# Optimization experiments

Measured on AMD Instinct MI355X. Metric: run time of the kernel, lower is better.

## Reference

```python
"""Hybrid streaming-encoder residual block: parallel token mixers with sigmoid-gated merge.

One trunk layer, repeated DEPTH times. All token mixers are chunk-causal (CHUNK = 64).
Each layer:
  adaLN modulation from the per-sequence conditioning vector c gives shift/scale/gate
  for the token-mixing sub-layer and the channel-mixing sub-layer.
  Token-mixing sub-layer on u = x*(1+scale)+shift:
    one combined input projection, columns partitioned into
      mixer A (LFM2-style short gated conv): B, C, h  -> y_A = B * causal_dwconv3(C * h)
      mixer B (DSA sparse attention): q, k, v (GQA, NoPE) + lightning indexer q_idx, k_idx, w_idx;
               each query keeps top-k keys by the indexer score among chunk-causal keys and
               attends over the gathered keys only
      branch gates g_A, g_B (per channel, from u)
    merged = sigmoid(g_A) * (y_A W_A) + sigmoid(g_B) * (y_B W_B); out = merged W_o
    x <- LayerNorm(alpha * x + (1 + gate) * out)             (DeepNorm post-norm)
  Channel-mixing sub-layer (ConvFFN gated MLP):
    [a, b] = u W_up; a = causal_dwconv3(a); y = (gelu(a) * b) W_down
    x <- LayerNorm(alpha * x + (1 + gate) * y)
Inputs: x (BATCH, SEQ, D_MODEL), c (BATCH, D_MODEL), per-layer weights stacked on a leading DEPTH axis.
Output: (BATCH, SEQ, D_MODEL).
"""
import jax, jax.numpy as jnp
from jax import lax
import numpy as np

D_MODEL = 2048
BATCH = 2
SEQ = 4096
DEPTH = 1

CHUNK = 64
CONV_W = 3
D_CONV = D_MODEL
N_HEADS = 16
N_KV_HEADS = 4
HEAD_DIM = 128
GROUP = N_HEADS // N_KV_HEADS
D_ATTN = N_HEADS * HEAD_DIM
D_KV = N_KV_HEADS * HEAD_DIM
IDX_HEADS = 16
IDX_DIM = 64
IDX_W_SCALE = (IDX_HEADS * IDX_DIM) ** -0.5
TOPK_MAX = 256
Q_BLOCK = 128
D_FF = 5632
ALPHA = (2.0 * DEPTH) ** 0.25
BETA = (8.0 * DEPTH) ** -0.25
LN_EPS = 1e-5
N_MOD = 6

_IN_SIZES = (D_CONV, D_CONV, D_CONV,
             D_ATTN, D_KV, D_KV,
             IDX_HEADS * IDX_DIM, IDX_DIM, IDX_HEADS,
             D_MODEL, D_MODEL)
D_IN = sum(_IN_SIZES)


def layer_norm(x, g, b):
    xf = x.astype(jnp.float32)
    mu = jnp.mean(xf, axis=-1, keepdims=True)
    var = jnp.mean(jnp.square(xf - mu), axis=-1, keepdims=True)
    y = (xf - mu) * lax.rsqrt(var + LN_EPS)
    return (y * g.astype(jnp.float32) + b.astype(jnp.float32)).astype(x.dtype)


def causal_dwconv(h, w):
    S = h.shape[1]
    hp = jnp.pad(h, ((0, 0), (CONV_W - 1, 0), (0, 0)))
    out = hp[:, 0:S] * w[0]
    for j in range(1, CONV_W):
        out = out + hp[:, j:j + S] * w[j]
    return out


def dsa_attention(q, k, v, q_idx, k_idx, w_idx):
    B, S = q.shape[0], q.shape[1]
    topk = min(TOPK_MAX, S // 4)
    nblk = S // Q_BLOCK
    key_pos = jnp.arange(S)
    f32 = jnp.float32
    k_idx32 = k_idx.astype(f32)

    def to_blocks(a):
        return jnp.swapaxes(a.reshape((B, nblk, Q_BLOCK) + a.shape[2:]), 0, 1)

    def block_fn(args):
        blk, qb, qib, wb = args
        q_pos = blk * Q_BLOCK + jnp.arange(Q_BLOCK)
        limit = (q_pos // CHUNK + 1) * CHUNK
        admissible = key_pos[None, :] < limit[:, None]
        dots = jnp.einsum('bqhd,bsd->bqhs', qib.astype(f32), k_idx32)
        score = jnp.einsum('bqh,bqhs->bqs', wb.astype(f32), jax.nn.relu(dots))
        score = jnp.where(admissible[None], score, -jnp.inf)
        _, sel = lax.top_k(score, topk)
        valid = sel < limit[None, :, None]
        ks = jax.vmap(lambda kb, ib: kb[ib])(k, sel)
        vs = jax.vmap(lambda vb, ib: vb[ib])(v, sel)
        qg = qb.reshape(B, Q_BLOCK, N_KV_HEADS, GROUP, HEAD_DIM)
        logits = jnp.einsum('bqngd,bqknd->bqngk', qg.astype(f32), ks.astype(f32)) * (HEAD_DIM ** -0.5)
        logits = jnp.where(valid[:, :, None, None, :], logits, -jnp.inf)
        p = jax.nn.softmax(logits, axis=-1)
        o = jnp.einsum('bqngk,bqknd->bqngd', p, vs.astype(f32))
        return o.reshape(B, Q_BLOCK, D_ATTN).astype(q.dtype)

    out = lax.map(block_fn, (jnp.arange(nblk), to_blocks(q), to_blocks(q_idx), to_blocks(w_idx)))
    return jnp.swapaxes(out, 0, 1).reshape(B, S, D_ATTN)


def setup_inputs(seed: int = 0) -> dict:
    key = jax.random.key(seed)
    ks = jax.random.split(key, 20)
    f32 = jnp.float32
    L = DEPTH

    def nrm(k, shape, scale):
        return jax.random.normal(k, shape, f32) * scale

    return {
        "x": nrm(ks[0], (BATCH, SEQ, D_MODEL), 1.0),
        "c": nrm(ks[1], (BATCH, D_MODEL), 1.0),
        "w_cond": nrm(ks[2], (L, D_MODEL, N_MOD * D_MODEL), 0.2 * D_MODEL ** -0.5),
        "b_cond": nrm(ks[3], (L, N_MOD * D_MODEL), 0.01),
        "w_in": nrm(ks[4], (L, D_MODEL, D_IN), D_MODEL ** -0.5),
        "conv_a": nrm(ks[5], (L, CONV_W, D_CONV), CONV_W ** -0.5),
        "idx_kn_g": 1.0 + nrm(ks[6], (L, IDX_DIM), 0.02),
        "idx_kn_b": nrm(ks[7], (L, IDX_DIM), 0.02),
        "w_a": nrm(ks[8], (L, D_CONV, D_MODEL), D_CONV ** -0.5),
        "w_b": nrm(ks[9], (L, D_ATTN, D_MODEL), D_ATTN ** -0.5),
        "w_o": nrm(ks[10], (L, D_MODEL, D_MODEL), BETA * D_MODEL ** -0.5),
        "ln1_g": 1.0 + nrm(ks[11], (L, D_MODEL), 0.02),
        "ln1_b": nrm(ks[12], (L, D_MODEL), 0.02),
        "w_up": nrm(ks[13], (L, D_MODEL, 2 * D_FF), D_MODEL ** -0.5),
        "conv_f": nrm(ks[14], (L, CONV_W, D_FF), CONV_W ** -0.5),
        "w_down": nrm(ks[15], (L, D_FF, D_MODEL), BETA * D_FF ** -0.5),
        "ln2_g": 1.0 + nrm(ks[16], (L, D_MODEL), 0.02),
        "ln2_b": nrm(ks[17], (L, D_MODEL), 0.02),
    }


def reference(x, c, w_cond, b_cond, w_in, conv_a, idx_kn_g, idx_kn_b, w_a, w_b, w_o,
              ln1_g, ln1_b, w_up, conv_f, w_down, ln2_g, ln2_b):
    B, S, D = x.shape
    offsets = [int(o) for o in np.cumsum(_IN_SIZES)[:-1]]
    c_act = jax.nn.silu(c)
    for l in range(DEPTH):
        mod = (jnp.einsum('bd,de->be', c_act, w_cond[l]) + b_cond[l])[:, None, :]
        sh_m, sc_m, g_m, sh_f, sc_f, g_f = jnp.split(mod, N_MOD, axis=-1)

        u = x * (1.0 + sc_m) + sh_m
        proj = jnp.einsum('bsd,de->bse', u, w_in[l])
        cb, cc, ch, q, k, v, qi, ki, wi, ga, gb = jnp.split(proj, offsets, axis=-1)

        y_a = cb * causal_dwconv(cc * ch, conv_a[l])

        ki = layer_norm(ki, idx_kn_g[l], idx_kn_b[l])
        y_b = dsa_attention(q.reshape(B, S, N_HEADS, HEAD_DIM),
                            k.reshape(B, S, N_KV_HEADS, HEAD_DIM),
                            v.reshape(B, S, N_KV_HEADS, HEAD_DIM),
                            qi.reshape(B, S, IDX_HEADS, IDX_DIM),
                            ki,
                            wi * IDX_W_SCALE)

        merged = (jax.nn.sigmoid(ga) * jnp.einsum('bsc,cd->bsd', y_a, w_a[l])
                  + jax.nn.sigmoid(gb) * jnp.einsum('bsc,cd->bsd', y_b, w_b[l]))
        mix_out = jnp.einsum('bsd,de->bse', merged, w_o[l])
        x = layer_norm(ALPHA * x + (1.0 + g_m) * mix_out, ln1_g[l], ln1_b[l])

        u = x * (1.0 + sc_f) + sh_f
        h_act, h_gate = jnp.split(jnp.einsum('bsd,df->bsf', u, w_up[l]), 2, axis=-1)
        h_act = causal_dwconv(h_act, conv_f[l])
        y = jnp.einsum('bsf,fd->bsd', jax.nn.gelu(h_act) * h_gate, w_down[l])
        x = layer_norm(ALPHA * x + (1.0 + g_f) * y, ln2_g[l], ln2_b[l])
    return x
```

## Files before the change

### kernel.hip

```cpp
#include <hip/hip_runtime.h>
#include <hip/hip_cooperative_groups.h>
#include <cstdio>
namespace cg = cooperative_groups;

#define LAS __attribute__((address_space(3)))
typedef unsigned short bf16_t;
typedef short bf16x8 __attribute__((ext_vector_type(8)));
typedef float f32x4 __attribute__((ext_vector_type(4)));
typedef float f32x16 __attribute__((ext_vector_type(16)));
typedef unsigned u32x4 __attribute__((ext_vector_type(4)));
typedef unsigned u32x2 __attribute__((ext_vector_type(2)));

#ifndef REP_P0
#define REP_P0 1
#endif
#ifndef REP_P1
#define REP_P1 1
#endif
#ifndef REP_P4
#define REP_P4 1
#endif
#ifndef REP_P4B
#define REP_P4B 1
#endif
// ... 8 lines not shown
constexpr int NWAVES = 8, NTHR = 512;
constexpr int LDS_BYTES = 147456;

constexpr size_t al256(size_t x) { return (x + 255) & ~(size_t)255; }
constexpr size_t WS_PART = 1u << 20;
constexpr size_t WS_MOD  = WS_PART + al256((size_t)8 * 2 * NMOD * 4);
constexpr size_t ACT     = (size_t)MT * DM * 2;
constexpr size_t WS_WA   = WS_MOD + al256((size_t)2 * NMOD * 4);
constexpr size_t WS_WB   = WS_WA + (size_t)DM * DM * 2;
constexpr size_t WS_WO   = WS_WB + (size_t)DM * DM * 2;
constexpr size_t WS_WUP  = WS_WO + (size_t)DM * DM * 2;
constexpr size_t WS_WD   = WS_WUP + (size_t)2 * DFF * DM * 2;
constexpr size_t WS_WIN  = WS_WD + (size_t)DM * DFF * 2;
constexpr size_t WS_U    = WS_WIN + (size_t)NPROJ * DM * 2;
constexpr size_t WS_CC   = WS_U + ACT;
constexpr size_t WS_CH   = WS_CC + ACT;
constexpr size_t WS_CB   = WS_CH + ACT;
constexpr size_t WS_Q    = WS_CB + ACT;
constexpr size_t WS_GA   = WS_Q + ACT;
constexpr size_t WS_GB   = WS_GA + ACT;
constexpr size_t WS_K    = WS_GB + ACT;
constexpr size_t WS_V    = WS_K + (size_t)MT * 512 * 2;
constexpr size_t WS_VT   = WS_V + (size_t)MT * 512 * 2;
constexpr size_t WS_QI   = WS_VT + (size_t)MT * 512 * 2;
constexpr size_t WS_KW   = WS_QI + (size_t)MT * 1024 * 2;
constexpr size_t WS_KIB  = WS_KW + (size_t)MT * 256 * 2;
constexpr size_t WS_WIF  = WS_KIB + (size_t)MT * 64 * 2;
constexpr size_t WS_MASK = WS_WIF + (size_t)MT * 16 * 4;
constexpr size_t WS_END  = WS_MASK + (size_t)MT * 64 * 8;
constexpr size_t WS_SCB  = WS_WIN;
constexpr size_t WS_Z    = WS_CC;
constexpr size_t WS_HA   = WS_CC;
constexpr size_t WS_HG   = WS_CC + (size_t)MT * DFF * 2;
constexpr size_t WS_Z2   = WS_CC;
static_assert(WS_HG + (size_t)MT * DFF * 2 <= WS_K, "up-proj overlay fits in the proj region");
static_assert(WS_SCB + (size_t)MT * SEQ * 4 <= WS_CB, "score buffer fits in WIN|U|CC|CH");

__device__ __forceinline__ unsigned cvt_pk_bf16(float lo, float hi) { unsigned r; asm volatile("v_cvt_pk_bf16_f32 %0, %1, %2" : "=v"(r) : "v"(lo), "v"(hi)); return r; }
__device__ __forceinline__ float bflo(unsigned w) { return __uint_as_float(w << 16); }
__device__ __forceinline__ float bfhi(unsigned w) { return __uint_as_float(w & 0xffff0000u); }
__device__ __forceinline__ float sigmoidf_(float g) { return __builtin_amdgcn_rcpf(1.0f + __expf(-g)); }
__device__ __forceinline__ float wave_sum(float v) {
#pragma unroll
    for (int o = 1; o < 64; o <<= 1) v += __shfl_xor(v, o);
    return v;
}

namespace pg8 {
constexpr int BM = 256, BK = 64, HALF = 128, HTB = HALF * BK * 2, STAGE_BYTES = 8 * HTB, NXCD = 8, WGM = 8;
__host__ __device__ __forceinline__ int lds_byte(int r, int c) { const int st = (r >> 4) * 2 + (c >> 5), rr = r & 15, cc = c & 31, ob = rr * 64 + cc * 2; return st * 1024 + (ob ^ (((ob >> 9) & 1) << 5)); }
__host__ __device__ __forceinline__ void stage_rc(int b, int& R, int& C) { const int st = b / 1024, sb = b % 1024, swz = sb ^ (((sb >> 9) & 1) << 5); R = (st >> 1) * 16 + swz / 64; C = (st & 1) * 32 + (swz % 64) / 2; }
__host__ __device__ __forceinline__ int perm32(int rho) { const int n = rho >> 4, i = rho & 15; return 8 * (i >> 2) + 4 * n + (i & 3); }
struct Unit { int pm, pn; };
struct Gemm { const bf16_t* A; const bf16_t* Bt; int M, N, K; };
struct StaticOrder {
    int nM, nN, nwg, G, c;
    __host__ __device__ void init(int M, int N, int G_, int c_) { nM = M / BM; nN = N / BM; nwg = nM * nN; G = G_; c = c_; }
    __host__ __device__ bool next(int i, Unit& u) const {
        const long L = (long)i * G + c; if (L >= nwg) return false;
        int wgid = (int)L; { const int q = nwg / NXCD, r = nwg % NXCD, xcd = wgid % NXCD, off = wgid / NXCD; wgid = (xcd < r ? xcd * (q + 1) : r * (q + 1) + (xcd - r) * q) + off; }
        const int nig = WGM * nN, gid = wgid / nig, fm = gid * WGM, gsz = (nM - fm) < WGM ? (nM - fm) : WGM;
        u.pm = fm + ((wgid % nig) % gsz); u.pn = (wgid % nig) / gsz; return true;
    }
};
template <class Epi>
__device__ __forceinline__ void gemm_phase(LAS unsigned char* lds, const Gemm g, const StaticOrder& S, const Epi& E) {
    const int tid = threadIdx.x, wid = __builtin_amdgcn_readfirstlane(tid >> 6), lane = tid & 63, wr = wid >> 2, wc = wid & 3, fr = lane & 15, fq = lane >> 4;
    const int K = g.K, nt = K / BK;
    unsigned voffA[2], voffB[2];
#pragma unroll
    for (int i = 0; i < 2; ++i) { int R, C; stage_rc(tid * 16 + i * 8192, R, C); const int Rb = (R & ~31) + perm32(R & 31);
        voffA[i] = (unsigned)(R * K + C) * 2u; voffB[i] = (unsigned)(Rb * K + C) * 2u; }
    const size_t kstep = (size_t)(BK * 2);
    const size_t hstep = (size_t)HALF * K * 2;
    const size_t tstep = 2 * hstep;
    const unsigned ldsw = (unsigned)wid * 1024u;
    const int aoff = lds_byte(wr * 64 + fr, fq * 8), boff = lds_byte(wc * 32 + fr, fq * 8);
#define PG8_SA(b, h) (((b) * 2 + (h)) * HTB)
#define PG8_SB(b, h) ((4 + (b) * 2 + (h)) * HTB)
#define PG8_STAGE(bufoff, gbase, voff) do { _Pragma("unroll") for (int _i = 0; _i < 2; ++_i) \
        __builtin_amdgcn_global_load_lds((const unsigned*)((const char*)(gbase) + (voff)[_i]), (LAS unsigned*)(lds + (bufoff) + ldsw + _i * 8192), 16, 0, 0); } while (0)
#define PG8_LDA(dst, b, h) do { _Pragma("unroll") for (int m = 0; m < 4; ++m) _Pragma("unroll") for (int k = 0; k < 2; ++k) dst[m][k] = *(const LAS bf16x8*)(lds + PG8_SA(b, h) + aoff + m * 2048 + k * 1024); } while (0)
#define PG8_LDB(dst, b, h) do { _Pragma("unroll") for (int n = 0; n < 2; ++n) _Pragma("unroll") for (int k = 0; k < 2; ++k) dst[n][k] = *(const LAS bf16x8*)(lds + PG8_SB(b, h) + boff + n * 2048 + k * 1024); } while (0)
#define PG8_MMA(ai, bj, At, Bt) do { __builtin_amdgcn_s_setprio(1); _Pragma("unroll") for (int m = 0; m < 4; ++m) _Pragma("unroll") for (int n = 0; n < 2; ++n) _Pragma("unroll") for (int k = 0; k < 2; ++k) \
        acc[ai][bj][m][n] = __builtin_amdgcn_mfma_f32_16x16x32_bf16(Bt[n][k], At[m][k], acc[ai][bj][m][n], 0, 0, 0); __builtin_amdgcn_s_setprio(0); } while (0)
#define PG8_WAIT_V(n) asm volatile("s_waitcnt vmcnt(" #n ")" ::: "memory")
#define PG8_WAIT_L(n) asm volatile("s_waitcnt lgkmcnt(" #n ")" ::: "memory")
#define PG8_BAR __builtin_amdgcn_s_barrier()
#define PG8_SCHED __builtin_amdgcn_sched_barrier(0)
    Unit cur, nxt; int ui = 0;
    if (!S.next(0, cur)) return;
    f32x4 acc[2][2][4][2];
#pragma unroll
    for (int a = 0; a < 2; ++a)
#pragma unroll
        for (int b = 0; b < 2; ++b)
#pragma unroll
            for (int m = 0; m < 4; ++m)
#pragma unroll
                for (int n = 0; n < 2; ++n) acc[a][b][m][n] = (f32x4){0.f, 0.f, 0.f, 0.f};
    bf16x8 At[4][2], B0[2][2], B1[2][2];
    const char* cA = (const char*)g.A + (size_t)cur.pm * tstep; const char* cB = (const char*)g.Bt + (size_t)cur.pn * tstep;
    PG8_STAGE(PG8_SB(0, 0), cB, voffB); PG8_STAGE(PG8_SA(0, 0), cA, voffA); PG8_STAGE(PG8_SB(0, 1), cB + hstep, voffB); PG8_STAGE(PG8_SA(0, 1), cA + hstep, voffA);
    if (wr == 1) PG8_BAR;
    PG8_WAIT_V(4); PG8_BAR;
    PG8_STAGE(PG8_SB(1, 0), cB + kstep, voffB); PG8_STAGE(PG8_SA(1, 0), cA + kstep, voffA); PG8_STAGE(PG8_SB(1, 1), cB + hstep + kstep, voffB);
    PG8_WAIT_V(6); PG8_BAR;
    for (;;) {
        const bool has_next = S.next(ui + 1, nxt);
        const char* nA = has_next ? (const char*)g.A + (size_t)nxt.pm * tstep : cA; const char* nB = has_next ? (const char*)g.Bt + (size_t)nxt.pn * tstep : cB;
        for (int t = 0; t < nt; t += 2) {
            const bool last = (t == nt - 2);
            const char* a1 = cA + (size_t)(t + 1) * kstep;
            const char* a2 = last ? nA : cA + (size_t)(t + 2) * kstep; const char* b2 = last ? nB : cB + (size_t)(t + 2) * kstep;
            const char* a3 = a2 + kstep; const char* b3 = b2 + kstep;
            PG8_LDB(B0, 0, 0); PG8_SCHED; PG8_LDA(At, 0, 0); PG8_STAGE(PG8_SA(1, 1), a1 + hstep, voffA);
            PG8_WAIT_L(8); PG8_BAR; PG8_WAIT_L(0); PG8_MMA(0, 0, At, B0); PG8_BAR; PG8_SCHED;
            PG8_LDB(B1, 0, 1); PG8_STAGE(PG8_SB(0, 0), b2, voffB);
            PG8_BAR; PG8_WAIT_L(0); PG8_MMA(0, 1, At, B1); PG8_BAR;
            PG8_LDA(At, 0, 1); PG8_STAGE(PG8_SA(0, 0), a2, voffA);
            PG8_BAR; PG8_WAIT_L(0); PG8_MMA(1, 0, At, B0); PG8_BAR; PG8_SCHED;
            PG8_STAGE(PG8_SB(0, 1), b2 + hstep, voffB);
            PG8_WAIT_V(6); PG8_BAR; PG8_MMA(1, 1, At, B1); PG8_BAR;
            PG8_LDB(B0, 1, 0); PG8_SCHED; PG8_LDA(At, 1, 0); PG8_STAGE(PG8_SA(0, 1), a2 + hstep, voffA);
            PG8_WAIT_L(8); PG8_BAR; PG8_WAIT_L(0); PG8_MMA(0, 0, At, B0); PG8_BAR; PG8_SCHED;
            PG8_LDB(B1, 1, 1); PG8_STAGE(PG8_SB(1, 0), b3, voffB);
            PG8_BAR; PG8_WAIT_L(0); PG8_MMA(0, 1, At, B1); PG8_BAR;
            PG8_LDA(At, 1, 1); PG8_STAGE(PG8_SA(1, 0), a3, voffA);
            PG8_BAR; PG8_WAIT_L(0); PG8_MMA(1, 0, At, B0); PG8_BAR; PG8_SCHED;
            PG8_STAGE(PG8_SB(1, 1), b3 + hstep, voffB);
            PG8_WAIT_V(6); PG8_BAR; PG8_MMA(1, 1, At, B1); PG8_BAR;
        }
        E(acc, cur, wr, wc, fr, fq);
        if (!has_next) break;
#pragma unroll
        for (int a = 0; a < 2; ++a)
#pragma unroll
            for (int b = 0; b < 2; ++b)
#pragma unroll
                for (int m = 0; m < 4; ++m)
#pragma unroll
                    for (int n = 0; n < 2; ++n) acc[a][b][m][n] = (f32x4){0.f, 0.f, 0.f, 0.f};
        cur = nxt; cA = nA; cB = nB; ++ui;
    }
    PG8_WAIT_V(0);
    if (wr == 0) PG8_BAR;
    PG8_BAR;
#undef PG8_SA
#undef PG8_SB
#undef PG8_STAGE
#undef PG8_LDA
#undef PG8_LDB
#undef PG8_MMA
#undef PG8_WAIT_V
#undef PG8_WAIT_L
#undef PG8_BAR
#undef PG8_SCHED
}
}

typedef f32x4 AccT[2][2][4][2];
#define EPI_LOOP_BEGIN \
    _Pragma("unroll") for (int ai = 0; ai < 2; ++ai) _Pragma("unroll") for (int m = 0; m < 4; ++m) { \
        const int row = u.pm * 256 + ai * 128 + wr * 64 + m * 16 + fr; \
        _Pragma("unroll") for (int bj = 0; bj < 2; ++bj) { const int ct = bj * 128 + wc * 32 + 8 * fq;   \
            const f32x4 v0 = acc[ai][bj][m][0], v1 = acc[ai][bj][m][1];
#define EPI_LOOP_END } }

struct EpiProj {
    unsigned char* ws;
    __device__ __forceinline__ void operator()(const AccT& acc, const pg8::Unit& u, int wr, int wc, int fr, int fq) const {
        const int pn = u.pn; bf16_t* base; int ld, c0;
        if (pn < 8)       { base = (bf16_t*)(ws + WS_CB); ld = 2048; c0 = pn * 256; }
        else if (pn < 16) { base = (bf16_t*)(ws + WS_CC); ld = 2048; c0 = (pn - 8) * 256; }
        else if (pn < 24) { base = (bf16_t*)(ws + WS_CH); ld = 2048; c0 = (pn - 16) * 256; }
        else if (pn < 32) { base = (bf16_t*)(ws + WS_Q);  ld = 2048; c0 = (pn - 24) * 256; }
        else if (pn < 34) { base = (bf16_t*)(ws + WS_K);  ld = 512;  c0 = (pn - 32) * 256; }
        else if (pn < 36) { base = (bf16_t*)(ws + WS_V);  ld = 512;  c0 = (pn - 34) * 256; }
        else if (pn < 40) { base = (bf16_t*)(ws + WS_QI); ld = 1024; c0 = (pn - 36) * 256; }
        else if (pn < 48) { base = (bf16_t*)(ws + WS_GA); ld = 2048; c0 = (pn - 40) * 256; }
        else if (pn < 56) { base = (bf16_t*)(ws + WS_GB); ld = 2048; c0 = (pn - 48) * 256; }
        else              { base = (bf16_t*)(ws + WS_KW); ld = 256;  c0 = 0; }
        EPI_LOOP_BEGIN
            u32x4 w; w.x = cvt_pk_bf16(v0[0], v0[1]); w.y = cvt_pk_bf16(v0[2], v0[3]); w.z = cvt_pk_bf16(v1[0], v1[1]); w.w = cvt_pk_bf16(v1[2], v1[3]);
            *(u32x4*)(base + (size_t)row * ld + c0 + ct) = w;
        EPI_LOOP_END
    }
};
__device__ __forceinline__ float dpp_ror1(float x) { return __builtin_bit_cast(float, __builtin_amdgcn_update_dpp(0, __builtin_bit_cast(int, x), 0x121, 0xf, 0xf, false)); }
__device__ __forceinline__ float dpp_ror2(float x) { return __builtin_bit_cast(float, __builtin_amdgcn_update_dpp(0, __builtin_bit_cast(int, x), 0x122, 0xf, 0xf, false)); }
__device__ __forceinline__ float gelu_tanh_(float v) { const float inner = 0.7978845608028654f * (v + 0.044715f * v * v * v); return v * __builtin_amdgcn_rcpf(1.0f + __expf(-2.0f * inner)); }
struct EpiUp {
    bf16_t* HH; float* SA  ; float* SG  ; const float* cw  ;
    __device__ __forceinline__ void operator()(const AccT& acc, const pg8::Unit& u, int wr, int wc, int fr, int fq) const {
        const int c0 = u.pn * 128 + wc * 32 + 8 * fq;
        float w0[8], w1[8], w2[8];
// ... 8 lines not shown
            for (int e = 0; e < 8; ++e) { pr1[e] = 0.f; pr2[e] = 0.f; }
#pragma unroll
            for (int m = 0; m < 4; ++m) {
                const int row = u.pm * 256 + ai * 128 + wr * 64 + m * 16 + fr;
                float y[8];
#pragma unroll
                for (int e = 0; e < 8; ++e) {
                    const float a = acc[ai][0][m][e >> 2][e & 3], g = acc[ai][1][m][e >> 2][e & 3];
                    const float r1 = dpp_ror1(a), r2 = dpp_ror2(a);
                    const float p1 = (fr >= 1) ? r1 : pr1[e], p2 = (fr >= 2) ? r2 : pr2[e];
                    pr1[e] = r1; pr2[e] = r2;
                    y[e] = gelu_tanh_(w0[e] * p2 + w1[e] * p1 + w2[e] * a) * g;
                }
                u32x4 w; w.x = cvt_pk_bf16(y[0], y[1]); w.y = cvt_pk_bf16(y[2], y[3]); w.z = cvt_pk_bf16(y[4], y[5]); w.w = cvt_pk_bf16(y[6], y[7]);
                *(u32x4*)(HH + (size_t)row * DFF + c0) = w;
                if (m == 0 && fr < 2) {
                    const int gi = row >> 6;
                    float* sa = SA + ((size_t)(gi * 4 + 2 + fr)) * DFF + c0; float* sg = SG + ((size_t)(gi * 2 + fr)) * DFF + c0;
                    *(f32x4*)(sa) = acc[ai][0][m][0]; *(f32x4*)(sa + 4) = acc[ai][0][m][1]; *(f32x4*)(sg) = acc[ai][1][m][0]; *(f32x4*)(sg + 4) = acc[ai][1][m][1];
                }
                if (m == 3 && fr >= 14) {
                    const int gi = (row >> 6) + 1;
                    float* sa = SA + ((size_t)(gi * 4 + (fr - 14))) * DFF + c0;
                    *(f32x4*)(sa) = acc[ai][0][m][0]; *(f32x4*)(sa + 4) = acc[ai][0][m][1];
                }
            }
        }
    }
};
struct EpiGate1 {
    const bf16_t* G; float* TMP;
    __device__ __forceinline__ void operator()(const AccT& acc, const pg8::Unit& u, int wr, int wc, int fr, int fq) const {
        EPI_LOOP_BEGIN
            const size_t off = (size_t)row * DM + u.pn * 256 + ct;
            const u32x4 g = *(const u32x4*)(G + off);
            f32x4 o0, o1;
            o0[0] = sigmoidf_(bflo(g.x)) * v0[0]; o0[1] = sigmoidf_(bfhi(g.x)) * v0[1]; o0[2] = sigmoidf_(bflo(g.y)) * v0[2]; o0[3] = sigmoidf_(bfhi(g.y)) * v0[3];
            o1[0] = sigmoidf_(bflo(g.z)) * v1[0]; o1[1] = sigmoidf_(bfhi(g.z)) * v1[1]; o1[2] = sigmoidf_(bflo(g.w)) * v1[2]; o1[3] = sigmoidf_(bfhi(g.w)) * v1[3];
            *(f32x4*)(TMP + off) = o0; *(f32x4*)(TMP + off + 4) = o1;
        EPI_LOOP_END
    }
};
struct EpiGate2 {
    const bf16_t* G; const float* TMP; bf16_t* OUT;
    __device__ __forceinline__ void operator()(const AccT& acc, const pg8::Unit& u, int wr, int wc, int fr, int fq) const {
        EPI_LOOP_BEGIN
            const size_t off = (size_t)row * DM + u.pn * 256 + ct;
            const u32x4 g = *(const u32x4*)(G + off);
            const f32x4 t0 = *(const f32x4*)(TMP + off), t1 = *(const f32x4*)(TMP + off + 4);
            f32x4 o0, o1;
            o0[0] = t0[0] + sigmoidf_(bflo(g.x)) * v0[0]; o0[1] = t0[1] + sigmoidf_(bfhi(g.x)) * v0[1]; o0[2] = t0[2] + sigmoidf_(bflo(g.y)) * v0[2]; o0[3] = t0[3] + sigmoidf_(bfhi(g.y)) * v0[3];
            o1[0] = t1[0] + sigmoidf_(bflo(g.z)) * v1[0]; o1[1] = t1[1] + sigmoidf_(bfhi(g.z)) * v1[1]; o1[2] = t1[2] + sigmoidf_(bflo(g.w)) * v1[2]; o1[3] = t1[3] + sigmoidf_(bfhi(g.w)) * v1[3];
            u32x4 w; w.x = cvt_pk_bf16(o0[0], o0[1]); w.y = cvt_pk_bf16(o0[2], o0[3]); w.z = cvt_pk_bf16(o1[0], o1[1]); w.w = cvt_pk_bf16(o1[2], o1[3]);
            *(u32x4*)(OUT + off) = w;
        EPI_LOOP_END
    }
};
struct EpiRes {
    const float* X; const float* gmod  ; float* Z;
    __device__ __forceinline__ void operator()(const AccT& acc, const pg8::Unit& u, int wr, int wc, int fr, int fq) const {
        const float* gm = gmod + (u.pm >= 16 ? NMOD : 0) + u.pn * 256;
        EPI_LOOP_BEGIN
            const size_t off = (size_t)row * DM + u.pn * 256 + ct;
            const f32x4 x0 = *(const f32x4*)(X + off), x1 = *(const f32x4*)(X + off + 4);
            const f32x4 g0 = *(const f32x4*)(gm + ct), g1 = *(const f32x4*)(gm + ct + 4);
            f32x4 o0, o1;
#pragma unroll
            for (int j = 0; j < 4; ++j) { o0[j] = ALPHA * x0[j] + (1.0f + g0[j]) * v0[j]; o1[j] = ALPHA * x1[j] + (1.0f + g1[j]) * v1[j]; }
            *(f32x4*)(Z + off) = o0; *(f32x4*)(Z + off + 4) = o1;
        EPI_LOOP_END
    }
};

template <int WIN>
__device__ __forceinline__ void transpose_item(const float* W, int K, int N, int NP, bf16_t* WT, LAS unsigned* scr, int item, int lane) {
    const int nblk = NP / 64, kb = item / nblk, nb = item % nblk, k0 = 64 * kb, n0 = 64 * nb;
    const int cl = lane & 15, kr = lane >> 4;
    const int np = n0 + 4 * cl; int sc = np; bool valid = true;
    if (WIN == 2) { const int tile = np >> 8, within = np & 255; sc = (within < 128) ? (128 * tile + within) : (DFF + 128 * tile + (within - 128)); }
    if (WIN == 1) {
        if (np < 10240) sc = np;
        else if (np < 12288) sc = 10320 + (np - 10240);
        else if (np < 14336) sc = 12368 + (np - 12288);
        else if (np < 14416) sc = 10240 + (np - 14336);
        else { valid = false; sc = 0; }
    }
    const float* src = W + (size_t)(k0 + 2 * kr) * N + sc;
    f32x4 va[8], vb[8];
#pragma unroll
    for (int i = 0; i < 8; ++i) {
        va[i] = *(const f32x4*)(src + (size_t)(8 * i) * N); vb[i] = *(const f32x4*)(src + (size_t)(8 * i + 1) * N);
        if (WIN == 1 && !valid) { va[i] = (f32x4){0.f, 0.f, 0.f, 0.f}; vb[i] = va[i]; } }
#pragma unroll
    for (int i = 0; i < 8; ++i)
#pragma unroll
        for (int j = 0; j < 4; ++j) scr[(4 * i + kr) * 65 + 4 * cl + j] = cvt_pk_bf16(va[i][j], vb[i][j]);
    asm volatile("s_waitcnt lgkmcnt(0)" ::: "memory");
    const int c = lane & 7;
#pragma unroll
    for (int j = 0; j < 8; ++j) { const int n = (lane >> 3) + 8 * j; const LAS unsigned* s = scr + (4 * c) * 65 + n;
        u32x4 o; o.x = s[0]; o.y = s[65]; o.z = s[130]; o.w = s[195];
        *(u32x4*)(WT + (size_t)(n0 + n) * K + k0 + 8 * c) = o; }
    asm volatile("s_waitcnt lgkmcnt(0)" ::: "memory");
}
__device__ __forceinline__ void transpose_rest(const float* w_a, const float* w_b, const float* w_o, const float* w_up, const float* w_down,
                                               bf16_t* WA_T, bf16_t* WB_T, bf16_t* WO_T, bf16_t* WUP_T, bf16_t* WD_T, LAS unsigned* scr, int w, int nw, int lane) {
// ... 101 lines not shown
    if (tid < 2) bst[tid] = 0u;
    if (bx == 0) for (int i = tid; i < XCD_BAR_WORDS; i += NTHR) __hip_atomic_store(BARW + i, 0u, __ATOMIC_RELAXED, __HIP_MEMORY_SCOPE_AGENT);

    for (int rep_ = 0; rep_ < REP_P0; ++rep_) {
    {
        LAS float* cact = (LAS float*)lds;
        for (int i = tid; i < 2 * DM; i += NTHR) { const float c = cvec[i]; cact[i] = c / (1.0f + __expf(-c)); }
        __syncthreads();
        for (int item = gw; item < 8 * 192; item += NGW) {
            const int kc = item / 192, cb = item % 192, col = cb * 64 + (lane & 15) * 4, kq = lane >> 4;
            f32x4 a0 = {0.f, 0.f, 0.f, 0.f}, a1 = {0.f, 0.f, 0.f, 0.f};
            const float* wp = w_cond + (size_t)(kc * 256 + kq) * NMOD + col;
#pragma unroll 8
            for (int i = 0; i < 64; ++i) { const f32x4 w = *(const f32x4*)(wp + (size_t)(4 * i) * NMOD); const int k = kc * 256 + kq + 4 * i;
                const float s0 = cact[k], s1 = cact[DM + k]; a0 += s0 * w; a1 += s1 * w; }
#pragma unroll
            for (int j = 0; j < 4; ++j) { a0[j] += __shfl_xor(a0[j], 16); a0[j] += __shfl_xor(a0[j], 32); a1[j] += __shfl_xor(a1[j], 16); a1[j] += __shfl_xor(a1[j], 32); }
            if (lane < 16) { *(f32x4*)(PART + (size_t)(kc * 2 + 0) * NMOD + col) = a0; *(f32x4*)(PART + (size_t)(kc * 2 + 1) * NMOD + col) = a1; }
        }
        LAS unsigned* scr = (LAS unsigned*)(lds + 16384 + wave * 8448);
        for (int it = gw; it < 32 * (NPROJ / 64); it += NGW) transpose_item<1>(w_in, DM, 14416, NPROJ, WIN_T, scr, it, lane);
    }
    __syncthreads();
    }
    grid.sync();
    const XcdBarrier xbar = xcd_barrier_post(BARW, bst);

    for (int rep_ = 0; rep_ < REP_P1; ++rep_) {
    {
        for (int idx = gtid; idx < 2 * NMOD; idx += NGT) { const int b = idx / NMOD, e = idx % NMOD; float s = b_cond[e];
#pragma unroll
            for (int kc = 0; kc < 8; ++kc) s += PART[(size_t)(kc * 2 + b) * NMOD + e];
            MOD[idx] = s; }
        for (int rb = vcu; rb < MT / 32; rb += G) {
            const int b = rb >> 7, col = (tid & 255) * 8, r0 = rb * 32 + (tid >> 8) * 16;
            f32x4 sh0 = *(const f32x4*)(b_cond + col), sh1 = *(const f32x4*)(b_cond + col + 4), sc0 = *(const f32x4*)(b_cond + DM + col), sc1 = *(const f32x4*)(b_cond + DM + col + 4);
#pragma unroll
            for (int kc = 0; kc < 8; ++kc) { const float* p = PART + (size_t)(kc * 2 + b) * NMOD + col;
                sh0 += *(const f32x4*)(p); sh1 += *(const f32x4*)(p + 4); sc0 += *(const f32x4*)(p + DM); sc1 += *(const f32x4*)(p + DM + 4); }
#pragma unroll 4
            for (int r = 0; r < 16; ++r) { const size_t off = (size_t)(r0 + r) * DM + col;
                const f32x4 x0 = *(const f32x4*)(x + off), x1 = *(const f32x4*)(x + off + 4);
                f32x4 u0, u1;
#pragma unroll
                for (int j = 0; j < 4; ++j) { u0[j] = x0[j] * (1.0f + sc0[j]) + sh0[j]; u1[j] = x1[j] * (1.0f + sc1[j]) + sh1[j]; }
                u32x4 w; w.x = cvt_pk_bf16(u0[0], u0[1]); w.y = cvt_pk_bf16(u0[2], u0[3]); w.z = cvt_pk_bf16(u1[0], u1[1]); w.w = cvt_pk_bf16(u1[2], u1[3]);
                *(u32x4*)(U + off) = w; }
        }
    }
    xcd_barrier(xbar);
    }

    {
        pg8::Gemm g{U, WIN_T, MT, NPROJ, DM}; pg8::StaticOrder S; S.init(MT, NPROJ, G, bx);
        { pg8::Unit tu; const int nfull = (MT / 256) * (NPROJ / 256) - 7 * G;
          if (nfull > 0 && nfull < G && !S.next(7, tu)) { LAS unsigned* scr = (LAS unsigned*)(lds + wave * 8448);
              transpose_rest(w_a, w_b, w_o, w_up, w_down, WA_T, WB_T, WO_T, WUP_T, WD_T, scr, (bx - nfull) * NWAVES + wave, (G - nfull) * NWAVES, lane); }
          else if (!(nfull > 0 && nfull < G)) { LAS unsigned* scr = (LAS unsigned*)(lds + wave * 8448);
              transpose_rest(w_a, w_b, w_o, w_up, w_down, WA_T, WB_T, WO_T, WUP_T, WD_T, scr, gw, NGW, lane); } }
        __syncthreads();
        EpiProj E{ws};
        pg8::gemm_phase<EpiProj>(lds, g, S, E);
    }
    xcd_barrier(xbar);

    {
        for (int un = gtid; un < (MT / 16) * 256; un += NGT) {
            const int cg8 = un & 255, rb = un >> 8, col = cg8 * 8, m0 = rb * 16, t0 = m0 & (SEQ - 1);
            float w0[8], w1[8], w2[8], p1[8], p2[8];
#pragma unroll
            for (int j = 0; j < 8; ++j) { w0[j] = conv_a[col + j]; w1[j] = conv_a[DM + col + j]; w2[j] = conv_a[2 * DM + col + j]; p1[j] = 0.f; p2[j] = 0.f; }
            if (t0 != 0) {
                const u32x4 c2 = *(const u32x4*)(CC + (size_t)(m0 - 2) * DM + col), h2 = *(const u32x4*)(CH + (size_t)(m0 - 2) * DM + col);
                const u32x4 c1 = *(const u32x4*)(CC + (size_t)(m0 - 1) * DM + col), h1 = *(const u32x4*)(CH + (size_t)(m0 - 1) * DM + col);
#pragma unroll
                for (int j = 0; j < 4; ++j) { p2[2 * j] = bflo(c2[j]) * bflo(h2[j]); p2[2 * j + 1] = bfhi(c2[j]) * bfhi(h2[j]); p1[2 * j] = bflo(c1[j]) * bflo(h1[j]); p1[2 * j + 1] = bfhi(c1[j]) * bfhi(h1[j]); }
            }
#pragma unroll 4
            for (int r = 0; r < 16; ++r) { const size_t off = (size_t)(m0 + r) * DM + col;
                const u32x4 cc = *(const u32x4*)(CC + off), ch = *(const u32x4*)(CH + off), cb = *(const u32x4*)(CB + off);
                float p0[8], y[8];
#pragma unroll
                for (int j = 0; j < 4; ++j) { p0[2 * j] = bflo(cc[j]) * bflo(ch[j]); p0[2 * j + 1] = bfhi(cc[j]) * bfhi(ch[j]); }
#pragma unroll
                for (int j = 0; j < 8; ++j) { const float cv = w0[j] * p2[j] + w1[j] * p1[j] + w2[j] * p0[j]; const float cbv = (j & 1) ? bfhi(cb[j >> 1]) : bflo(cb[j >> 1]); y[j] = cbv * cv; p2[j] = p1[j]; p1[j] = p0[j]; }
                u32x4 w; w.x = cvt_pk_bf16(y[0], y[1]); w.y = cvt_pk_bf16(y[2], y[3]); w.z = cvt_pk_bf16(y[4], y[5]); w.w = cvt_pk_bf16(y[6], y[7]);
                *(u32x4*)(CB + off) = w; }
        }
        for (int un = vcu; un < NB * 4 * 64; un += G) {
            const int sb = un & 63, n = (un >> 6) & 3, b = un >> 8;
            LAS unsigned short* tl = (LAS unsigned short*)lds;
            __syncthreads();
#pragma unroll
            for (int j = 0; j < 2; ++j) { const int q = tid + 512 * j, row = q >> 4, ch = q & 15;
                const u32x4 v = *(const u32x4*)(VB + (size_t)(b * SEQ + sb * 64 + row) * 512 + n * 128 + ch * 8);
                LAS unsigned* d = (LAS unsigned*)(tl + row * 130 + ch * 8); d[0] = v.x; d[1] = v.y; d[2] = v.z; d[3] = v.w; }
            __syncthreads();
#pragma unroll
            for (int j = 0; j < 2; ++j) { const int q = tid + 512 * j, s8 = q & 7, d = q >> 3;
                unsigned e[8];
#pragma unroll
                for (int k = 0; k < 8; ++k) e[k] = tl[(s8 * 8 + k) * 130 + d];
                u32x4 w; w.x = e[0] | (e[1] << 16); w.y = e[2] | (e[3] << 16); w.z = e[4] | (e[5] << 16); w.w = e[6] | (e[7] << 16);
                *(u32x4*)(VT + ((size_t)((b * 4 + n) * 128 + d)) * SEQ + sb * 64 + s8 * 8) = w; }
        }
        __syncthreads();
        for (int m = gtid; m < MT; m += NGT) {
// ... 233 lines not shown
                const float alpha = __builtin_amdgcn_exp2f(mrun - msafe);
                float ls = 0.f;
#pragma unroll
                for (int sub = 0; sub < 2; ++sub)
#pragma unroll
                    for (int i = 0; i < 16; ++i) { const float p = __builtin_amdgcn_exp2f(st[sub][i] - msafe); st[sub][i] = p; ls += p; }
                lrun = lrun * alpha + ls; mrun = mnew;
                if (grow) {
#pragma unroll
                    for (int dt = 0; dt < 4; ++dt)
#pragma unroll
                        for (int i = 0; i < 16; ++i) o[dt][i] *= alpha;
                }
#pragma unroll
                for (int sub = 0; sub < 2; ++sub)
#pragma unroll
                    for (int s = 0; s < 2; ++s) {
                        u32x4 pw; pw.x = cvt_pk_bf16(st[sub][8 * s + 0], st[sub][8 * s + 1]); pw.y = cvt_pk_bf16(st[sub][8 * s + 2], st[sub][8 * s + 3]);
                        pw.z = cvt_pk_bf16(st[sub][8 * s + 4], st[sub][8 * s + 5]); pw.w = cvt_pk_bf16(st[sub][8 * s + 6], st[sub][8 * s + 7]);
                        const bf16x8 pf = __builtin_bit_cast(bf16x8, pw);
                        u32x4 vw[4];
#pragma unroll
                        for (int dt = 0; dt < 4; ++dt) {
                            const LAS unsigned char* vp = lds + buf + 17408 + (32 * dt + r) * 136 + (32 * sub + 16 * s + 4 * h) * 2;
                            const u32x2 lo = *(const LAS u32x2*)(vp), hi = *(const LAS u32x2*)(vp + 16);
                            vw[dt] = (u32x4){lo.x, lo.y, hi.x, hi.y};
                        }
#pragma unroll
                        for (int dt = 0; dt < 4; ++dt) o[dt] = __builtin_amdgcn_mfma_f32_32x32x16_bf16(__builtin_bit_cast(bf16x8, vw[dt]), pf, o[dt], 0, 0, 0);
                        __builtin_amdgcn_sched_group_barrier(0x100, 8, 0); __builtin_amdgcn_sched_group_barrier(0x008, 4, 0);
                    }
                if (more) { const int nb2 = ((kt + 1) & 1) * 34816;
                    *(LAS u32x4*)(lds + nb2 + kd0) = pk0; *(LAS u32x4*)(lds + nb2 + kd1) = pk1;
                    *(LAS u32x2*)(lds + nb2 + vd0) = (u32x2){pv0.x, pv0.y}; *(LAS u32x2*)(lds + nb2 + vd0 + 8) = (u32x2){pv0.z, pv0.w};
                    *(LAS u32x2*)(lds + nb2 + vd1) = (u32x2){pv1.x, pv1.y}; *(LAS u32x2*)(lds + nb2 + vd1 + 8) = (u32x2){pv1.z, pv1.w}; }
                __syncthreads();
            }
            const float ltot = lrun + __shfl_xor(lrun, 32);
            const float inv = 1.0f / ltot;
            bf16_t* op = (rep_ + 1 < REP_P5 ? (bf16_t*)Z : Q) + (size_t)mq * DM + hq * 128 + 4 * h;
#pragma unroll
            for (int dt = 0; dt < 4; ++dt)
#pragma unroll
                for (int g4 = 0; g4 < 4; ++g4) {
                    u32x2 w; w.x = cvt_pk_bf16(o[dt][4 * g4 + 0] * inv, o[dt][4 * g4 + 1] * inv); w.y = cvt_pk_bf16(o[dt][4 * g4 + 2] * inv, o[dt][4 * g4 + 3] * inv);
                    *(u32x2*)(op + 32 * dt + 8 * g4) = w; }
        }
    }
    xcd_barrier(xbar);
    }

    {
        pg8::StaticOrder S; S.init(MT, DM, G, bx);
        { pg8::Gemm g{CB, WA_T, MT, DM, DM}; EpiGate1 E{GA, TMP}; pg8::gemm_phase<EpiGate1>(lds, g, S, E); }
        { pg8::Gemm g{Q, WB_T, MT, DM, DM}; EpiGate2 E{GB, TMP, U}; pg8::gemm_phase<EpiGate2>(lds, g, S, E); }
    }
    xcd_barrier(xbar);

    {
        pg8::Gemm g{U, WO_T, MT, DM, DM}; pg8::StaticOrder S; S.init(MT, DM, G, bx);
        EpiRes E{x, MOD + 2 * DM, Z};
        pg8::gemm_phase<EpiRes>(lds, g, S, E);
    }
    xcd_barrier(xbar);

    for (int m = gw; m < MT; m += NGW) {
        const int b = m >> 12;
        const float* zr = Z + (size_t)m * DM;
        f32x4 v[8]; float s = 0.f;
#pragma unroll
        for (int j = 0; j < 8; ++j) { v[j] = *(const f32x4*)(zr + j * 256 + lane * 4); s += (v[j][0] + v[j][1]) + (v[j][2] + v[j][3]); }
        const float mu = wave_sum(s) * (1.0f / DM); float s2 = 0.f;
#pragma unroll
        for (int j = 0; j < 8; ++j) { v[j] = v[j] - mu; s2 += (v[j][0] * v[j][0] + v[j][1] * v[j][1]) + (v[j][2] * v[j][2] + v[j][3] * v[j][3]); }
        const float rstd = rsqrtf(wave_sum(s2) * (1.0f / DM) + LN_EPS);
        const float* shf = MOD + (size_t)b * NMOD + 3 * DM; const float* scf = MOD + (size_t)b * NMOD + 4 * DM;
#pragma unroll
        for (int j = 0; j < 8; ++j) { const int col = j * 256 + lane * 4;
            const f32x4 gg = *(const f32x4*)(ln1_g + col), bb = *(const f32x4*)(ln1_b + col), sc4 = *(const f32x4*)(scf + col), sh4 = *(const f32x4*)(shf + col);
            f32x4 y, uu;
#pragma unroll
            for (int k = 0; k < 4; ++k) { y[k] = v[j][k] * rstd * gg[k] + bb[k]; uu[k] = y[k] * (1.0f + sc4[k]) + sh4[k]; }
            *(f32x4*)(X1 + (size_t)m * DM + col) = y;
            u32x2 w; w.x = cvt_pk_bf16(uu[0], uu[1]); w.y = cvt_pk_bf16(uu[2], uu[3]);
            *(u32x2*)(U + (size_t)m * DM + col) = w; }
    }
    xcd_barrier(xbar);

    {
        pg8::Gemm g{U, WUP_T, MT, 2 * DFF, DM}; pg8::StaticOrder S; S.init(MT, 2 * DFF, G, bx);
        EpiUp E{HG, SA, SG, conv_f};
        pg8::gemm_phase<EpiUp>(lds, g, S, E);
    }
    xcd_barrier(xbar);

    for (int un = gtid; un < 256 * (DFF / 4); un += NGT) {
        const int c4 = (un % (DFF / 4)) * 4, br = un / (DFF / 4), gi = br >> 1, lo = br & 1, row = gi * 64 + lo, t = row & (SEQ - 1);
        const f32x4 s0 = *(const f32x4*)(SA + ((size_t)(gi * 4 + 0)) * DFF + c4), s1 = *(const f32x4*)(SA + ((size_t)(gi * 4 + 1)) * DFF + c4),
                    s2 = *(const f32x4*)(SA + ((size_t)(gi * 4 + 2)) * DFF + c4), s3 = *(const f32x4*)(SA + ((size_t)(gi * 4 + 3)) * DFF + c4);
        const f32x4 gt = *(const f32x4*)(SG + ((size_t)(gi * 2 + lo)) * DFF + c4);
        const f32x4 w0 = *(const f32x4*)(conv_f + c4), w1 = *(const f32x4*)(conv_f + DFF + c4), w2 = *(const f32x4*)(conv_f + 2 * DFF + c4);
        float y[4];
#pragma unroll
        for (int j = 0; j < 4; ++j) {
            const float a0 = lo ? s3[j] : s2[j];
            float a1 = lo ? s2[j] : s1[j], a2 = lo ? s1[j] : s0[j];
            if (t < 1) a1 = 0.f;
            if (t < 2) a2 = 0.f;
            y[j] = gelu_tanh_(w0[j] * a2 + w1[j] * a1 + w2[j] * a0) * gt[j];
        }
        u32x2 w; w.x = cvt_pk_bf16(y[0], y[1]); w.y = cvt_pk_bf16(y[2], y[3]);
        *(u32x2*)(HG + (size_t)row * DFF + c4) = w;
    }
    xcd_barrier(xbar);

    {
        pg8::Gemm g{HG, WD_T, MT, DM, DFF}; pg8::StaticOrder S; S.init(MT, DM, G, bx);
        EpiRes E{X1, MOD + 5 * DM, Z2};
        pg8::gemm_phase<EpiRes>(lds, g, S, E);
    }
    xcd_barrier(xbar);

    for (int m = gw; m < MT; m += NGW) {
        const float* zr = Z2 + (size_t)m * DM;
        f32x4 v[8]; float s = 0.f;
#pragma unroll
        for (int j = 0; j < 8; ++j) { v[j] = *(const f32x4*)(zr + j * 256 + lane * 4); s += (v[j][0] + v[j][1]) + (v[j][2] + v[j][3]); }
        const float mu = wave_sum(s) * (1.0f / DM); float s2 = 0.f;
#pragma unroll
        for (int j = 0; j < 8; ++j) { v[j] = v[j] - mu; s2 += (v[j][0] * v[j][0] + v[j][1] * v[j][1]) + (v[j][2] * v[j][2] + v[j][3] * v[j][3]); }
        const float rstd = rsqrtf(wave_sum(s2) * (1.0f / DM) + LN_EPS);
#pragma unroll
        for (int j = 0; j < 8; ++j) { const int col = j * 256 + lane * 4;
            const f32x4 gg = *(const f32x4*)(ln2_g + col), bb = *(const f32x4*)(ln2_b + col);
            f32x4 y;
#pragma unroll
            for (int k = 0; k < 4; ++k) y[k] = v[j][k] * rstd * gg[k] + bb[k];
            *(f32x4*)(out + (size_t)m * DM + col) = y; }
    }
}

extern "C" void kernel_launch(void* const* d_in, const int* in_sizes, int n_in, void* d_out, int out_size, void* d_ws, size_t ws_size, hipStream_t stream) {
    static int grid_blocks = 0;
    if (grid_blocks == 0) {
        if (n_in != 18 || ws_size < WS_END) { fprintf(stderr, "kernel_launch: unexpected n_in %d or ws_size %zu (< %zu)\n", n_in, ws_size, (size_t)WS_END); grid_blocks = -1; return; }
        int dev = 0, cus = 0, per_cu = 0;
        hipGetDevice(&dev);
        hipDeviceGetAttribute(&cus, hipDeviceAttributeMultiprocessorCount, dev);
        if (hipFuncSetAttribute((const void*)fwd_megakernel, hipFuncAttributeMaxDynamicSharedMemorySize, LDS_BYTES) != hipSuccess) { fprintf(stderr, "kernel_launch: hipFuncSetAttribute failed\n"); grid_blocks = -1; return; }
        hipOccupancyMaxActiveBlocksPerMultiprocessor(&per_cu, (const void*)fwd_megakernel, NTHR, LDS_BYTES);
        if (per_cu < 1) { fprintf(stderr, "kernel_launch: occupancy query says %d\n", per_cu); per_cu = 1; }
        (void)hipGetLastError();
        grid_blocks = cus * per_cu;
    }
    if (grid_blocks < 0) return;
    Args a{};
    for (int i = 0; i < 18; ++i) a.in[i] = (const float*)d_in[i];
    a.out = (float*)d_out; a.ws = (unsigned char*)d_ws;
    void* kargs[] = {&a};
    hipError_t e = hipLaunchCooperativeKernel((const void*)fwd_megakernel, dim3(grid_blocks), dim3(NTHR), kargs, LDS_BYTES, stream);
    if (e != hipSuccess) fprintf(stderr, "cooperative launch failed: %s (grid %d)\n", hipGetErrorString(e), grid_blocks);
}
```

Baseline: 1.777 ms.

## Fuse branch-A and branch-B output GEMMs into one accumulating pass with gate rescaling

Merges the two back-to-back GEMMs (y_A W_A and y_B W_B) into one persistent pass per tile. After the first K-loop, the accumulator is rescaled in registers by sigmoid(g_A)/sigmoid(g_B), then the second GEMM accumulates into it and is scaled by sigmoid(g_B) at the end. This removes the fp32 TMP round trip through global memory and one epilogue, and it keeps the prefetch pipeline running across both GEMMs. The cost is an extra divide-like gate ratio, which could lose precision or overflow when sigmoid(g_B) is tiny, and a more complex scheduling loop.

```diff
diff --git a/kernel.hip b/kernel.hip
--- a/kernel.hip
+++ b/kernel.hip
@@ -84,7 +84,7 @@
 __host__ __device__ __forceinline__ void stage_rc(int b, int& R, int& C) { const int st = b / 1024, sb = b % 1024, swz = sb ^ (((sb >> 9) & 1) << 5); R = (st >> 1) * 16 + swz / 64; C = (st & 1) * 32 + (swz % 64) / 2; }
 __host__ __device__ __forceinline__ int perm32(int rho) { const int n = rho >> 4, i = rho & 15; return 8 * (i >> 2) + 4 * n + (i & 3); }
 struct Unit { int pm, pn; };
-struct Gemm { const bf16_t* A; const bf16_t* Bt; int M, N, K; };
+struct Gemm { const bf16_t* A; const bf16_t* Bt; int M, N, K; const bf16_t* A2; const bf16_t* Bt2; };
 struct StaticOrder {
     int nM, nN, nwg, G, c;
     __host__ __device__ void init(int M, int N, int G_, int c_) { nM = M / BM; nN = N / BM; nwg = nM * nN; G = G_; c = c_; }
@@ -95,7 +95,7 @@
         u.pm = fm + ((wgid % nig) % gsz); u.pn = (wgid % nig) / gsz; return true;
     }
 };
-template <class Epi>
+template <class Epi, bool TWO = false>
 __device__ __forceinline__ void gemm_phase(LAS unsigned char* lds, const Gemm g, const StaticOrder& S, const Epi& E) {
     const int tid = threadIdx.x, wid = __builtin_amdgcn_readfirstlane(tid >> 6), lane = tid & 63, wr = wid >> 2, wc = wid & 3, fr = lane & 15, fq = lane >> 4;
     const int K = g.K, nt = K / BK;
@@ -120,7 +120,7 @@
 #define PG8_WAIT_L(n) asm volatile("s_waitcnt lgkmcnt(" #n ")" ::: "memory")
 #define PG8_BAR __builtin_amdgcn_s_barrier()
 #define PG8_SCHED __builtin_amdgcn_sched_barrier(0)
-    Unit cur, nxt; int ui = 0;
+    Unit cur, nxt; int ui = 0, cst = 0;
     if (!S.next(0, cur)) return;
     f32x4 acc[2][2][4][2];
 #pragma unroll
@@ -139,8 +139,10 @@
     PG8_STAGE(PG8_SB(1, 0), cB + kstep, voffB); PG8_STAGE(PG8_SA(1, 0), cA + kstep, voffA); PG8_STAGE(PG8_SB(1, 1), cB + hstep + kstep, voffB);
     PG8_WAIT_V(6); PG8_BAR;
     for (;;) {
-        const bool has_next = S.next(ui + 1, nxt);
-        const char* nA = has_next ? (const char*)g.A + (size_t)nxt.pm * tstep : cA; const char* nB = has_next ? (const char*)g.Bt + (size_t)nxt.pn * tstep : cB;
+        bool has_next; int nst = 0;
+        if (TWO && cst == 0) { has_next = true; nxt = cur; nst = 1; } else has_next = S.next(ui + 1, nxt);
+        const char* nA = has_next ? (const char*)((TWO && nst) ? g.A2 : g.A) + (size_t)nxt.pm * tstep : cA;
+        const char* nB = has_next ? (const char*)((TWO && nst) ? g.Bt2 : g.Bt) + (size_t)nxt.pn * tstep : cB;
         for (int t = 0; t < nt; t += 2) {
             const bool last = (t == nt - 2);
             const char* a1 = cA + (size_t)(t + 1) * kstep;
@@ -163,8 +165,10 @@
             PG8_STAGE(PG8_SB(1, 1), b3 + hstep, voffB);
             PG8_WAIT_V(6); PG8_BAR; PG8_MMA(1, 1, At, B1); PG8_BAR;
         }
-        E(acc, cur, wr, wc, fr, fq);
+        if constexpr (TWO) { if (cst == 0) E.mid(acc, cur, wr, wc, fr, fq); else E(acc, cur, wr, wc, fr, fq); }
+        else E(acc, cur, wr, wc, fr, fq);
         if (!has_next) break;
+        if (!(TWO && cst == 0)) {
 #pragma unroll
         for (int a = 0; a < 2; ++a)
 #pragma unroll
@@ -173,7 +177,9 @@
                 for (int m = 0; m < 4; ++m)
 #pragma unroll
                     for (int n = 0; n < 2; ++n) acc[a][b][m][n] = (f32x4){0.f, 0.f, 0.f, 0.f};
-        cur = nxt; cA = nA; cB = nB; ++ui;
+        }
+        cur = nxt; cA = nA; cB = nB;
+        if (TWO) { if (cst == 1) ++ui; cst = nst; } else ++ui;
     }
     PG8_WAIT_V(0);
     if (wr == 0) PG8_BAR;
@@ -288,6 +294,33 @@
             o0[0] = t0[0] + sigmoidf_(bflo(g.x)) * v0[0]; o0[1] = t0[1] + sigmoidf_(bfhi(g.x)) * v0[1]; o0[2] = t0[2] + sigmoidf_(bflo(g.y)) * v0[2]; o0[3] = t0[3] + sigmoidf_(bfhi(g.y)) * v0[3];
             o1[0] = t1[0] + sigmoidf_(bflo(g.z)) * v1[0]; o1[1] = t1[1] + sigmoidf_(bfhi(g.z)) * v1[1]; o1[2] = t1[2] + sigmoidf_(bflo(g.w)) * v1[2]; o1[3] = t1[3] + sigmoidf_(bfhi(g.w)) * v1[3];
             u32x4 w; w.x = cvt_pk_bf16(o0[0], o0[1]); w.y = cvt_pk_bf16(o0[2], o0[3]); w.z = cvt_pk_bf16(o1[0], o1[1]); w.w = cvt_pk_bf16(o1[2], o1[3]);
+            *(u32x4*)(OUT + off) = w;
+        EPI_LOOP_END
+    }
+};
+struct EpiMerged {
+    const bf16_t* Ga; const bf16_t* Gb; bf16_t* OUT;
+    __device__ __forceinline__ void mid(AccT& acc, const pg8::Unit& u, int wr, int wc, int fr, int fq) const {
+#pragma unroll
+        for (int ai = 0; ai < 2; ++ai)
+#pragma unroll
+            for (int m = 0; m < 4; ++m) { const int row = u.pm * 256 + ai * 128 + wr * 64 + m * 16 + fr;
+#pragma unroll
+                for (int bj = 0; bj < 2; ++bj) { const size_t off = (size_t)row * DM + u.pn * 256 + bj * 128 + wc * 32 + 8 * fq;
+                    const u32x4 ga = *(const u32x4*)(Ga + off), gb = *(const u32x4*)(Gb + off);
+#pragma unroll
+                    for (int k = 0; k < 4; ++k) {
+                        const float a0 = bflo(ga[k]), a1 = bfhi(ga[k]), b0 = bflo(gb[k]), b1 = bfhi(gb[k]);
+                        const float r0 = (1.0f + __expf(-b0)) * __builtin_amdgcn_rcpf(1.0f + __expf(-a0)), r1 = (1.0f + __expf(-b1)) * __builtin_amdgcn_rcpf(1.0f + __expf(-a1));
+                        acc[ai][bj][m][k >> 1][(k & 1) * 2] *= r0; acc[ai][bj][m][k >> 1][(k & 1) * 2 + 1] *= r1;
+                    } } }
+    }
+    __device__ __forceinline__ void operator()(const AccT& acc, const pg8::Unit& u, int wr, int wc, int fr, int fq) const {
+        EPI_LOOP_BEGIN
+            const size_t off = (size_t)row * DM + u.pn * 256 + ct;
+            const u32x4 g = *(const u32x4*)(Gb + off);
+            u32x4 w; w.x = cvt_pk_bf16(sigmoidf_(bflo(g.x)) * v0[0], sigmoidf_(bfhi(g.x)) * v0[1]); w.y = cvt_pk_bf16(sigmoidf_(bflo(g.y)) * v0[2], sigmoidf_(bfhi(g.y)) * v0[3]);
+            w.z = cvt_pk_bf16(sigmoidf_(bflo(g.z)) * v1[0], sigmoidf_(bfhi(g.z)) * v1[1]); w.w = cvt_pk_bf16(sigmoidf_(bflo(g.w)) * v1[2], sigmoidf_(bfhi(g.w)) * v1[3]);
             *(u32x4*)(OUT + off) = w;
         EPI_LOOP_END
     }
@@ -495,7 +528,7 @@
     }
 
     {
-        pg8::Gemm g{U, WIN_T, MT, NPROJ, DM}; pg8::StaticOrder S; S.init(MT, NPROJ, G, bx);
+        pg8::Gemm g{U, WIN_T, MT, NPROJ, DM, nullptr, nullptr}; pg8::StaticOrder S; S.init(MT, NPROJ, G, bx);
         { pg8::Unit tu; const int nfull = (MT / 256) * (NPROJ / 256) - 7 * G;
           if (nfull > 0 && nfull < G && !S.next(7, tu)) { LAS unsigned* scr = (LAS unsigned*)(lds + wave * 8448);
               transpose_rest(w_a, w_b, w_o, w_up, w_down, WA_T, WB_T, WO_T, WUP_T, WD_T, scr, (bx - nfull) * NWAVES + wave, (G - nfull) * NWAVES, lane); }
@@ -835,13 +868,13 @@
 
     {
         pg8::StaticOrder S; S.init(MT, DM, G, bx);
-        { pg8::Gemm g{CB, WA_T, MT, DM, DM}; EpiGate1 E{GA, TMP}; pg8::gemm_phase<EpiGate1>(lds, g, S, E); }
-        { pg8::Gemm g{Q, WB_T, MT, DM, DM}; EpiGate2 E{GB, TMP, U}; pg8::gemm_phase<EpiGate2>(lds, g, S, E); }
+        pg8::Gemm g{CB, WA_T, MT, DM, DM, Q, WB_T}; EpiMerged E{GA, GB, U};
+        pg8::gemm_phase<EpiMerged, true>(lds, g, S, E);
     }
     xcd_barrier(xbar);
 
     {
-        pg8::Gemm g{U, WO_T, MT, DM, DM}; pg8::StaticOrder S; S.init(MT, DM, G, bx);
+        pg8::Gemm g{U, WO_T, MT, DM, DM, nullptr, nullptr}; pg8::StaticOrder S; S.init(MT, DM, G, bx);
         EpiRes E{x, MOD + 2 * DM, Z};
         pg8::gemm_phase<EpiRes>(lds, g, S, E);
     }
@@ -871,7 +904,7 @@
     xcd_barrier(xbar);
 
     {
-        pg8::Gemm g{U, WUP_T, MT, 2 * DFF, DM}; pg8::StaticOrder S; S.init(MT, 2 * DFF, G, bx);
+        pg8::Gemm g{U, WUP_T, MT, 2 * DFF, DM, nullptr, nullptr}; pg8::StaticOrder S; S.init(MT, 2 * DFF, G, bx);
         EpiUp E{HG, SA, SG, conv_f};
         pg8::gemm_phase<EpiUp>(lds, g, S, E);
     }
@@ -898,7 +931,7 @@
     xcd_barrier(xbar);
 
     {
-        pg8::Gemm g{HG, WD_T, MT, DM, DFF}; pg8::StaticOrder S; S.init(MT, DM, G, bx);
+        pg8::Gemm g{HG, WD_T, MT, DM, DFF, nullptr, nullptr}; pg8::StaticOrder S; S.init(MT, DM, G, bx);
         EpiRes E{X1, MOD + 5 * DM, Z2};
         pg8::gemm_phase<EpiRes>(lds, g, S, E);
     }
```

Result: faster. 1.737 ms (-2.2%).
